# Kernel optimization log

Measured on AMD Instinct MI355X. Metric: run time of the kernel, lower is better.

The kernel has to match this reference:

```python
"""Hybrid bidirectional encoder trunk: DEPTH layers, each a single pre-norm mixer sub-layer.

Each layer: adaLN(c) shift/scale on RMSNorm(x) -> one combined input projection whose
columns are partitioned among four parallel token mixers (A windowed GQA with sink,
B LongNet dilated mixture, C QK-normed dense GQA with 2-D axial rotary, D 2-D
neighbourhood attention with relative bias), each with its own SiLU gate path ->
per-branch projection to D_MODEL -> per-channel sigmoid merge gates (Griffin style)
-> one output projection -> adaLN gate -> residual add. Final RMSNorm.

Inputs: x (BATCH, SEQ, D_MODEL), c (BATCH, D_MODEL); per-layer parameters stacked on a
leading DEPTH axis. Output: (BATCH, SEQ, D_MODEL).
"""
import jax, jax.numpy as jnp
from jax import lax

D_MODEL = 2048
BATCH = 2
SEQ = 8192
DEPTH = 4

HEAD_DIM = 128
ROPE_THETA = 10000.0
GRID_W = 64
BLOCK = 128
EPS = 1e-6
NEG_INF = -1e30
A_HEADS = 4
A_KV = 2
A_WINDOW = 128
B_HEADS = 4
B_KV = 4
B_PATTERNS = ((128, 1), (512, 4), (2048, 16))
C_HEADS = 4
C_KV = 2
D_HEADS = 4
D_KV = 4
NA_ROWS = 8
NA_COLS = 16

MIXER_HEADS = ((A_HEADS, A_KV), (B_HEADS, B_KV), (C_HEADS, C_KV), (D_HEADS, D_KV))
N_BRANCH = 4
BRANCH_W = A_HEADS * HEAD_DIM
IN_COLS = sum((2 * h + 2 * kv) * HEAD_DIM for h, kv in MIXER_HEADS)


def rms_norm(x, g):
    xf = x.astype(jnp.float32)
    y = xf * lax.rsqrt(jnp.mean(xf * xf, axis=-1, keepdims=True) + EPS)
    return (y * g.astype(jnp.float32)).astype(x.dtype)


def rope_tables(pos, dim):
    inv = ROPE_THETA ** (-jnp.arange(0, dim, 2, dtype=jnp.float32) / dim)
    ang = pos.astype(jnp.float32)[:, None] * inv[None, :]
    ang = jnp.concatenate([ang, ang], axis=-1)
    return (jnp.cos(ang), jnp.sin(ang))


def apply_rope(x, cos, sin):
    xf = x.astype(jnp.float32)
    x1, x2 = jnp.split(xf, 2, axis=-1)
    return (xf * cos + jnp.concatenate([-x2, x1], axis=-1) * sin).astype(x.dtype)


def apply_axial_rope(x, cos_r, sin_r, cos_c, sin_c):
    half = x.shape[-1] // 2
    return jnp.concatenate([apply_rope(x[..., :half], cos_r, sin_r),
                            apply_rope(x[..., half:], cos_c, sin_c)], axis=-1)


def column_split_points():
    points, total = [], 0
    for heads, kv in MIXER_HEADS:
        for width in (heads * HEAD_DIM, kv * HEAD_DIM, kv * HEAD_DIM, heads * HEAD_DIM):
            total += width
            points.append(total)
    return points[:-1]


def to_q_heads(t, n_kv):
    b, s, _ = t.shape
    return t.reshape(b, s, n_kv, -1, HEAD_DIM).transpose(0, 2, 3, 1, 4)


def to_kv_heads(t):
    b, s, _ = t.shape
    return t.reshape(b, s, -1, HEAD_DIM).transpose(0, 2, 1, 3)


def merge_heads(y):
    return jnp.moveaxis(y, -2, 1).reshape(y.shape[0], y.shape[-2], -1)


def banded_attention(q, k, v, reach, sink=None):
    """Bidirectional band attention |s - t| <= reach in query blocks of BLOCK.
    q: (N, Hkv, G, L, hd); k, v: (N, Hkv, L, hd). Returns out (N, Hkv, G, L, hd), lse (N, Hkv, G, L).
    sink: optional (Hkv, G) per-head logit added to every softmax denominator."""
    n, hkv, g, length, hd = q.shape
    blk = min(BLOCK, length)
    nb = -(-length // blk)
    lp = nb * blk
    qb = jnp.pad(q, ((0, 0), (0, 0), (0, 0), (0, lp - length), (0, 0))).reshape(n, hkv, g, nb, blk, hd)
    pad_kv = ((0, 0), (0, 0), (reach, lp - length + reach), (0, 0))
    kp = jnp.pad(k, pad_kv)
    vp = jnp.pad(v, pad_kv)
    span = blk + 2 * reach
    idx = jnp.arange(nb)[:, None] * blk + jnp.arange(span)[None, :]
    kband = kp[:, :, idx]
    vband = vp[:, :, idx]
    kpos = (idx - reach)[:, None, :]
    qpos = (jnp.arange(nb)[:, None] * blk + jnp.arange(blk)[None, :])[:, :, None]
    mask = (jnp.abs(qpos - kpos) <= reach) & (kpos >= 0) & (kpos < length)
    s = jnp.einsum('nhgbqd,nhbkd->nhgbqk', qb, kband).astype(jnp.float32) * (hd ** -0.5)
    s = jnp.where(mask, s, NEG_INF)
    m = jnp.max(s, axis=-1)
    if sink is not None:
        sink_b = sink.astype(jnp.float32)[None, :, :, None, None]
        m = jnp.maximum(m, sink_b)
    p = jnp.exp(s - m[..., None])
    den = jnp.sum(p, axis=-1)
    if sink is not None:
        den = den + jnp.exp(sink_b - m)
    o = jnp.einsum('nhgbqk,nhbkd->nhgbqd', p.astype(v.dtype), vband).astype(jnp.float32) / den[..., None]
    o = o.reshape(n, hkv, g, lp, hd)[:, :, :, :length].astype(q.dtype)
    lse = (m + jnp.log(den)).reshape(n, hkv, g, lp)[..., :length]
    return o, lse


def dilated_attention(q, k, v):
    """LongNet-style mixture of dilations, centred windows. q: (B, Hkv, G, S, hd).
    Pattern (window, d): keys at t + j*d, |j*d| <= window/2, gathered by stride as the
    residue-class subsequences; outputs combined with weights proportional to softmax denominators."""
    bsz, hkv, g, seq, hd = q.shape
    outs, lses = [], []
    for window, dil in B_PATTERNS:
        reach = (window // 2) // dil
        length = seq // dil
        qd = q.reshape(bsz, hkv, g, length, dil, hd).transpose(0, 4, 1, 2, 3, 5).reshape(bsz * dil, hkv, g, length, hd)
        kd = k.reshape(bsz, hkv, length, dil, hd).transpose(0, 3, 1, 2, 4).reshape(bsz * dil, hkv, length, hd)
        vd = v.reshape(bsz, hkv, length, dil, hd).transpose(0, 3, 1, 2, 4).reshape(bsz * dil, hkv, length, hd)
        o, lse = banded_attention(qd, kd, vd, reach)
        outs.append(o.reshape(bsz, dil, hkv, g, length, hd).transpose(0, 2, 3, 4, 1, 5).reshape(bsz, hkv, g, seq, hd))
        lses.append(lse.reshape(bsz, dil, hkv, g, length).transpose(0, 2, 3, 4, 1).reshape(bsz, hkv, g, seq))
    w = jax.nn.softmax(jnp.stack(lses, axis=0), axis=0)
    return jnp.sum(w[..., None] * jnp.stack(outs, axis=0).astype(jnp.float32), axis=0).astype(q.dtype)


def dense_block_attention(q, k, v):
    """Full bidirectional GQA swept over BLOCK-query blocks. q: (B, Hkv, G, S, hd); k, v: (B, Hkv, S, hd)."""
    bsz, hkv, g, seq, hd = q.shape
    nb = seq // BLOCK
    qb = jnp.moveaxis(q.reshape(bsz, hkv, g, nb, BLOCK, hd), 3, 0)

    def attend(qi):
        s = jnp.einsum('nhgqd,nhkd->nhgqk', qi, k).astype(jnp.float32) * (hd ** -0.5)
        p = jax.nn.softmax(s, axis=-1)
        return jnp.einsum('nhgqk,nhkd->nhgqd', p.astype(v.dtype), v)

    o = lax.map(attend, qb)
    return jnp.moveaxis(o, 0, 3).reshape(bsz, hkv, g, seq, hd)


def neighbourhood_attention(q, k, v, rel_bias, rows):
    """2-D neighbourhood attention on the (rows, GRID_W) grid with a kr x kc clamped window
    and learned per-head bias over the 2-D offset. q, k, v: (B, H, S, hd); rel_bias: (H, 2*NA_ROWS-1, 2*NA_COLS-1)."""
    bsz, heads, seq, hd = q.shape
    kr = min(NA_ROWS, rows)
    kc = min(NA_COLS, GRID_W)
    qg = q.reshape(bsz, heads, rows, GRID_W, hd)
    kg = k.reshape(bsz, heads, rows, GRID_W, hd)
    vg = v.reshape(bsz, heads, rows, GRID_W, hd)
    r = jnp.arange(rows)
    col = jnp.arange(GRID_W)
    row_start = jnp.clip(r - kr // 2, 0, rows - kr)
    row_idx = row_start[:, None] + jnp.arange(kr)[None, :]
    col_start = jnp.clip(col - kc // 2, 0, GRID_W - kc)
    col_mask = (col[None, :] >= col_start[:, None]) & (col[None, :] < col_start[:, None] + kc)
    kblk = kg[:, :, row_idx].reshape(bsz, heads, rows, kr * GRID_W, hd)
    vblk = vg[:, :, row_idx].reshape(bsz, heads, rows, kr * GRID_W, hd)
    dr = row_idx - r[:, None]
    dc = jnp.clip(col[None, :] - col[:, None], -(NA_COLS - 1), NA_COLS - 1)
    bias = rel_bias[:, (dr + NA_ROWS - 1)[:, None, :, None], (dc + NA_COLS - 1)[None, :, None, :]]
    bias = bias.reshape(heads, rows, GRID_W, kr * GRID_W).astype(jnp.float32)
    mask = jnp.broadcast_to(col_mask[:, None, :], (GRID_W, kr, GRID_W)).reshape(GRID_W, kr * GRID_W)
    s = jnp.einsum('bhrqd,bhrkd->bhrqk', qg, kblk).astype(jnp.float32) * (hd ** -0.5) + bias
    s = jnp.where(mask, s, NEG_INF)
    p = jax.nn.softmax(s, axis=-1)
    o = jnp.einsum('bhrqk,bhrkd->bhrqd', p.astype(v.dtype), vblk)
    return o.reshape(bsz, heads, seq, hd)


def setup_inputs(seed: int = 0) -> dict:
    key = jax.random.key(seed)
    ks = jax.random.split(key, 14)
    nrm = jax.random.normal
    f32 = jnp.float32
    return {
        "x": nrm(ks[0], (BATCH, SEQ, D_MODEL), f32),
        "c": nrm(ks[1], (BATCH, D_MODEL), f32),
        "norm_g": 1.0 + 0.02 * nrm(ks[2], (DEPTH, D_MODEL), f32),
        "w_ada": nrm(ks[3], (DEPTH, D_MODEL, 3 * D_MODEL), f32) * D_MODEL ** -0.5,
        "b_ada": 0.01 * nrm(ks[4], (DEPTH, 3 * D_MODEL), f32),
        "w_in": nrm(ks[5], (DEPTH, D_MODEL, IN_COLS), f32) * D_MODEL ** -0.5,
        "a_sink": nrm(ks[6], (DEPTH, A_HEADS), f32),
        "c_q_norm": 1.0 + 0.02 * nrm(ks[7], (DEPTH, HEAD_DIM), f32),
        "c_k_norm": 1.0 + 0.02 * nrm(ks[8], (DEPTH, HEAD_DIM), f32),
        "d_rel_bias": 0.1 * nrm(ks[9], (DEPTH, D_HEADS, 2 * NA_ROWS - 1, 2 * NA_COLS - 1), f32),
        "w_gate_merge": nrm(ks[10], (DEPTH, D_MODEL, N_BRANCH * D_MODEL), f32) * D_MODEL ** -0.5,
        "w_branch": nrm(ks[11], (DEPTH, N_BRANCH, BRANCH_W, D_MODEL), f32) * BRANCH_W ** -0.5,
        "w_out": nrm(ks[12], (DEPTH, D_MODEL, D_MODEL), f32) * D_MODEL ** -0.5,
        "final_g": 1.0 + 0.02 * nrm(ks[13], (D_MODEL,), f32),
    }


def reference(x, c, norm_g, w_ada, b_ada, w_in, a_sink, c_q_norm, c_k_norm, d_rel_bias, w_gate_merge, w_branch, w_out, final_g):
    bsz, seq, dm = x.shape
    rows = seq // GRID_W
    pos = jnp.arange(seq, dtype=jnp.int32)
    cos1, sin1 = rope_tables(pos, HEAD_DIM)
    axial = rope_tables(pos // GRID_W, HEAD_DIM // 2) + rope_tables(pos % GRID_W, HEAD_DIM // 2)
    split_points = column_split_points()
    cond = jax.nn.silu(c)
    for layer in range(DEPTH):
        shift, scale, gate = jnp.split(cond @ w_ada[layer] + b_ada[layer], 3, axis=-1)
        h = rms_norm(x, norm_g[layer]) * (1.0 + scale[:, None, :]) + shift[:, None, :]
        (qa, ka, va, ga, qb, kb, vb, gb, qc, kc, vc, gc, qd, kd, vd, gd) = jnp.split(h @ w_in[layer], split_points, axis=-1)
        ya, _ = banded_attention(apply_rope(to_q_heads(qa, A_KV), cos1, sin1),
                                 apply_rope(to_kv_heads(ka), cos1, sin1), to_kv_heads(va),
                                 A_WINDOW, a_sink[layer].reshape(A_KV, A_HEADS // A_KV))
        yb = dilated_attention(apply_rope(to_q_heads(qb, B_KV), cos1, sin1),
                               apply_rope(to_kv_heads(kb), cos1, sin1), to_kv_heads(vb))
        yc = dense_block_attention(apply_axial_rope(rms_norm(to_q_heads(qc, C_KV), c_q_norm[layer]), *axial),
                                   apply_axial_rope(rms_norm(to_kv_heads(kc), c_k_norm[layer]), *axial),
                                   to_kv_heads(vc))
        yd = neighbourhood_attention(to_kv_heads(qd), to_kv_heads(kd), to_kv_heads(vd), d_rel_bias[layer], rows)
        branches = jnp.stack([merge_heads(ya) * jax.nn.silu(ga), merge_heads(yb) * jax.nn.silu(gb),
                              merge_heads(yc) * jax.nn.silu(gc), merge_heads(yd) * jax.nn.silu(gd)], axis=2)
        proj = jnp.einsum('bsnw,nwd->bsnd', branches, w_branch[layer])
        merge_gate = jax.nn.sigmoid((h @ w_gate_merge[layer]).reshape(bsz, seq, N_BRANCH, dm))
        x = x + gate[:, None, :] * (jnp.sum(merge_gate * proj, axis=2) @ w_out[layer])
    return rms_norm(x, final_g)
```

## Files before the change

kernel.hip:

```cpp
#include <hip/hip_runtime.h>
#include <hip/hip_bf16.h>
#include <hip/hip_cooperative_groups.h>
#include <cstdio>
#include <cstdint>
#include <cmath>
namespace cg = cooperative_groups;

#define LAS __attribute__((address_space(3)))
typedef unsigned short bf16_t;
typedef short bf16x8 __attribute__((ext_vector_type(8)));
typedef short s16x4 __attribute__((ext_vector_type(4)));
typedef float f32x4 __attribute__((ext_vector_type(4)));
typedef float f32x2 __attribute__((ext_vector_type(2)));
typedef float f32x16 __attribute__((ext_vector_type(16)));
typedef unsigned u32x4 __attribute__((ext_vector_type(4)));
typedef unsigned u32x2 __attribute__((ext_vector_type(2)));

__constant__ float INV64[64] = {1.000000000e+00f, 8.659643531e-01f, 7.498942018e-01f, 6.493816376e-01f, 5.623413324e-01f, 4.869675338e-01f, 4.216965139e-01f, 3.651741147e-01f, 3.162277639e-01f, 2.738419771e-01f, 2.371373773e-01f, 2.053525001e-01f, 1.778279394e-01f, 1.539926529e-01f, 1.333521456e-01f, 1.154781953e-01f, 1.000000015e-01f, 8.659642935e-02f, 7.498942316e-02f, 6.493816525e-02f, 5.623413250e-02f, 4.869675264e-02f, 4.216964915e-02f, 3.651741147e-02f, 3.162277490e-02f, 2.738419548e-02f, 2.371373773e-02f, 2.053525113e-02f, 1.778279431e-02f, 1.539926510e-02f, 1.333521400e-02f, 1.154781971e-02f, 9.999999776e-03f, 8.659643121e-03f, 7.498942316e-03f, 6.493816152e-03f, 5.623413250e-03f, 4.869675264e-03f, 4.216964822e-03f, 3.651741194e-03f, 3.162277630e-03f, 2.738419687e-03f, 2.371373819e-03f, 2.053525066e-03f, 1.778279431e-03f, 1.539926510e-03f, 1.333521446e-03f, 1.154782018e-03f, 1.000000047e-03f, 8.659643354e-04f, 7.498941850e-04f, 6.493816036e-04f, 5.623413017e-04f, 4.869675322e-04f, 4.216965172e-04f, 3.651741135e-04f, 3.162277571e-04f, 2.738419571e-04f, 2.371373703e-04f, 2.053525095e-04f, 1.778279402e-04f, 1.539926598e-04f, 1.333521504e-04f, 1.154782003e-04f};
__constant__ float INV32[32] = {1.000000000e+00f, 7.498942018e-01f, 5.623413324e-01f, 4.216965139e-01f, 3.162277639e-01f, 2.371373773e-01f, 1.778279394e-01f, 1.333521456e-01f, 1.000000015e-01f, 7.498942316e-02f, 5.623413250e-02f, 4.216964915e-02f, 3.162277490e-02f, 2.371373773e-02f, 1.778279431e-02f, 1.333521400e-02f, 9.999999776e-03f, 7.498942316e-03f, 5.623413250e-03f, 4.216964822e-03f, 3.162277630e-03f, 2.371373819e-03f, 1.778279431e-03f, 1.333521446e-03f, 1.000000047e-03f, 7.498941850e-04f, 5.623413017e-04f, 4.216965172e-04f, 3.162277571e-04f, 2.371373703e-04f, 1.778279402e-04f, 1.333521504e-04f};

constexpr int DM = 2048, SEQ = 8192, NB = 2, NTOK = NB * SEQ, DEPTH = 4;
constexpr int INC = 7168, GMC = 8192, N1 = INC + GMC;
constexpr float EPS = 1e-6f;
constexpr int QA = 0, KA = 512, VA = 768, GA = 1024, QB_ = 1536, KB_ = 2048, VB_ = 2560, GB_ = 3072, QC = 3584, KC = 4096, VC = 4352, GC = 4608, QD = 5120, KD = 5632, VD = 6144, GD = 6656;

constexpr size_t WS_WT1 = 0;
constexpr size_t WS_WT2 = WS_WT1 + (size_t)DEPTH * N1 * DM * 2;
constexpr size_t WS_WT3 = WS_WT2 + (size_t)DEPTH * DM * DM * 2;
constexpr size_t WS_H = WS_WT3 + (size_t)DEPTH * DM * DM * 2;
constexpr size_t WS_QKVG = WS_H + (size_t)NTOK * DM * 2;
constexpr size_t WS_MG = WS_QKVG + (size_t)NTOK * INC * 2;
constexpr size_t WS_PO = WS_MG + (size_t)NTOK * GMC * 2;
constexpr size_t WS_PLSE = WS_PO + (size_t)3 * NTOK * 512 * 2;
constexpr size_t WS_ADA = WS_PLSE + (size_t)3 * NTOK * 4 * 4;
constexpr size_t WS_END = WS_ADA + (size_t)DEPTH * NB * 3 * DM * 4;

__device__ __forceinline__ unsigned cvt_pk_bf16(float lo, float hi) { unsigned r; asm volatile("v_cvt_pk_bf16_f32 %0, %1, %2" : "=v"(r) : "v"(lo), "v"(hi)); return r; }
__device__ __forceinline__ float bf_lo(unsigned w) { return __uint_as_float(w << 16); }
__device__ __forceinline__ float bf_hi(unsigned w) { return __uint_as_float(w & 0xffff0000u); }
__device__ __forceinline__ float bf2f(bf16_t v) { return __uint_as_float(((unsigned)v) << 16); }
__device__ __forceinline__ bf16_t f2bf(float f) { return (bf16_t)(cvt_pk_bf16(f, 0.f) & 0xffffu); }
__device__ __forceinline__ float sigmoidf_(float v) { return __builtin_amdgcn_rcpf(1.0f + __expf(-v)); }

namespace pg8 {
constexpr int BM = 256, BK = 64, HALF = 128, HTB = HALF * BK * 2, STAGE_BYTES = 8 * HTB, NXCD = 8, WGM = 8;
__host__ __device__ __forceinline__ int lds_byte(int r, int c) { const int st = (r >> 4) * 2 + (c >> 5), rr = r & 15, cc = c & 31, ob = rr * 64 + cc * 2; return st * 1024 + (ob ^ (((ob >> 9) & 1) << 5)); }
__host__ __device__ __forceinline__ void stage_rc(int b, int& R, int& C) { const int st = b / 1024, sb = b % 1024, swz = sb ^ (((sb >> 9) & 1) << 5); R = (st >> 1) * 16 + swz / 64; C = (st & 1) * 32 + (swz % 64) / 2; }
__host__ __device__ __forceinline__ int perm32(int rho) { const int n = rho >> 4, i = rho & 15; return 8 * (i >> 2) + 4 * n + (i & 3); }

struct Unit { int pm, pn, seg; };
struct Gemm { const bf16_t* A; const bf16_t* Bt; int ld; int kseg; };

struct Order {
    int nM, nN, nwg, G, c, segshift;
    __device__ void init(int M, int N, int G_, int c_, int segshift_) { nM = M / BM; nN = N / BM; nwg = nM * nN; G = G_; c = c_; segshift = segshift_; }
    __device__ bool next(int i, Unit& u) const {
        const long L = (long)(i >> segshift) * G + c; if (L >= nwg) return false;
        int wgid = (int)L; { const int q = nwg / NXCD, r = nwg % NXCD, xcd = wgid % NXCD, off = wgid / NXCD; wgid = (xcd < r ? xcd * (q + 1) : r * (q + 1) + (xcd - r) * q) + off; }
        const int nig = WGM * nN, gid = wgid / nig, fm = gid * WGM, gsz = (nM - fm) < WGM ? (nM - fm) : WGM;
        u.pm = fm + ((wgid % nig) % gsz); u.pn = (wgid % nig) / gsz; u.seg = i & ((1 << segshift) - 1); return true;
    }
};


__host__ __device__ __forceinline__ int g1_row(int n) {
    const bool rope = (n < 768) || (n >= 1536 && n < 2560);
    if (!rope) return n;
    const int hb = n & ~127, d = n & 127, dd = d & 63;
    return hb + 8 * (dd >> 2) + (dd & 3) + ((d >> 6) << 2);
}
struct EpiG1 {
    static constexpr bool PERM = true;
    bf16_t* qkvg; bf16_t* mg;
    __device__ __forceinline__ bool zero_after(const Unit&) const { return true; }
    __device__ __forceinline__ void operator()(f32x4 (&acc)[2][2][4][2], const Unit& u, int wr, int wc, int fr, int fq) const {
        const int row0 = u.pm * BM + wr * 64 + fr; const int pn = u.pn;
        if (pn <= 2 || (pn >= 6 && pn <= 9)) {
            const int g4 = (4 * wc + fq) * 4;
            const f32x4 inv = *(const f32x4*)(INV64 + g4);
#pragma unroll
            for (int ai = 0; ai < 2; ++ai)
#pragma unroll
                for (int m = 0; m < 4; ++m) { const int row = row0 + ai * HALF + m * 16; const float pos = (float)(row & (SEQ - 1));
                    bf16_t* rowp = qkvg + (size_t)row * INC + pn * BM + g4;
                    f32x4 cs, sn;
#pragma unroll
                    for (int e = 0; e < 4; ++e) { const float ang = pos * inv[e]; double rev = (double)ang * 0.15915494309189535; rev -= __builtin_rint(rev);
                        const float fr_ = (float)rev; sn[e] = __builtin_amdgcn_sinf(fr_); cs[e] = __builtin_amdgcn_cosf(fr_); }
#pragma unroll
                    for (int bj = 0; bj < 2; ++bj) { const f32x4 a = acc[ai][bj][m][0], b = acc[ai][bj][m][1];
                        const f32x4 oa = a * cs - b * sn, ob = b * cs + a * sn;
                        u32x2 wa, wb; wa.x = cvt_pk_bf16(oa[0], oa[1]); wa.y = cvt_pk_bf16(oa[2], oa[3]); wb.x = cvt_pk_bf16(ob[0], ob[1]); wb.y = cvt_pk_bf16(ob[2], ob[3]);
                        *(u32x2*)(rowp + bj * HALF) = wa; *(u32x2*)(rowp + bj * HALF + 64) = wb; } }
            return;
        }
        int mode, ldc, colt; bf16_t* base;
        if (pn < 28) { base = qkvg; ldc = INC; colt = pn * BM; mode = (pn == 4 || pn == 5 || pn == 12 || pn == 13 || pn == 18 || pn == 19 || pn == 26 || pn == 27) ? 1 : 0; }
        else { base = mg; ldc = GMC; colt = (pn - 28) * BM; mode = 2; }
        const int col0 = colt + wc * 32 + 8 * fq;
#pragma unroll
        for (int ai = 0; ai < 2; ++ai)
#pragma unroll
            for (int m = 0; m < 4; ++m) { bf16_t* rowp = base + (size_t)(row0 + ai * HALF + m * 16) * ldc + col0;
#pragma unroll
                for (int bj = 0; bj < 2; ++bj) { f32x4 v0 = acc[ai][bj][m][0], v1 = acc[ai][bj][m][1];
                    if (mode != 0) {
#pragma unroll
                        for (int e = 0; e < 4; ++e) { const float s0 = sigmoidf_(v0[e]), s1 = sigmoidf_(v1[e]); v0[e] = (mode == 1) ? v0[e] * s0 : s0; v1[e] = (mode == 1) ? v1[e] * s1 : s1; }
                    }
                    u32x4 w; w.x = cvt_pk_bf16(v0[0], v0[1]); w.y = cvt_pk_bf16(v0[2], v0[3]); w.z = cvt_pk_bf16(v1[0], v1[1]); w.w = cvt_pk_bf16(v1[2], v1[3]);
                    *(u32x4*)(rowp + bj * HALF) = w; } }
    }
};
struct EpiG2 {
    static constexpr bool PERM = true;
    const bf16_t* mg; bf16_t* out;
    __device__ __forceinline__ bool zero_after(const Unit& u) const { return u.seg == 3; }
    __device__ __forceinline__ void operator()(f32x4 (&acc)[2][2][4][2], const Unit& u, int wr, int wc, int fr, int fq) const {
// ... 272 lines not shown
#define SWRITE(b, i) do { *(LAS bf16x8*)(V_lds + (b) * SHM_V + vst0) = sr_[i].vs0;          \
    *(LAS bf16x8*)(V_lds + (b) * SHM_V + vst1) = sr_[i].vs1; int kc = sc * 2;               \
    *(LAS bf16x8*)(K_lds + (b) * SHM_K + KSWZ(sr, kc)) = sr_[i].ks0;                       \
    *(LAS bf16x8*)(K_lds + (b) * SHM_K + KSWZ(32 + sr, kc)) = sr_[i].ks1; } while (0)
#define SWAIT() do { if constexpr (SD == 2) asm volatile("s_waitcnt vmcnt(4)" ::: "memory"); else asm volatile("s_waitcnt vmcnt(0)" ::: "memory"); } while (0)
#define RESC(a) do { if (__any((a) < 1.f)) { if (hi == 0) al_l[r32] = (a); asm volatile("s_waitcnt lgkmcnt(0)" ::: "memory"); \
    for (int d = 0; d < 4; ++d) for (int r = 0; r < 16; ++r) o[d][r] *= al_l[crow(r, hi)]; } } while (0)
  f32x16 pA0, pA1, pB0, pB1; float mnA, mnB, alA, alB; bf16x8 pa0, pa1, pa2, pa3;
  constexpr int SE = 0, SO = SD - 1;
  SLOAD(SE, 0); asm volatile("s_waitcnt vmcnt(0)" ::: "memory"); SWRITE(0, SE); __syncthreads();
  qkt(pA0, pA1, K_lds, qr, r32, hi); mask.apply(pA0, pA1, 0, wid, r32, hi); partialSM(pA0, pA1, m_reg, mnA, alA);
  SLOAD(SO, KVBLK); if constexpr (SD == 2) { if (2 < NT) SLOAD(SE, 2 * KVBLK); }
  SWAIT(); SWRITE(1, SO); __syncthreads();
  for (int j = 1; j + 1 < NT; j += 2) {
    SBAR(); qkt(pB0, pB1, K_lds + SHM_K, qr, r32, hi);
    finishSM(pA0, pA1, alA, l_reg, pa0, pa1, pa2, pa3); SBAR();
    SLOAD(SO, (j + SD) * KVBLK); SBAR();
    pv_d0(o, vb0, pa0, pa1, pa2, pa3); mask.apply(pB0, pB1, j, wid, r32, hi); partialSM(pB0, pB1, m_reg, mnB, alB);
    __syncthreads(); SWAIT(); SWRITE(0, SE);
    RESC(alB); __syncthreads();
    SBAR(); qkt(pA0, pA1, K_lds, qr, r32, hi);
    finishSM(pB0, pB1, alB, l_reg, pa0, pa1, pa2, pa3); SBAR();
    if (SD == 1 || j + 3 < NT) SLOAD(SE, (j + 1 + SD) * KVBLK); SBAR();
    pv_d0(o, vb0 + (int)SHM_V, pa0, pa1, pa2, pa3); mask.apply(pA0, pA1, j + 1, wid, r32, hi); partialSM(pA0, pA1, m_reg, mnA, alA);
    __syncthreads(); SWAIT(); SWRITE(1, SO);
    RESC(alA); __syncthreads();
  }
  SBAR(); qkt(pB0, pB1, K_lds + SHM_K, qr, r32, hi);
  finishSM(pA0, pA1, alA, l_reg, pa0, pa1, pa2, pa3); SBAR();
  pv_d0(o, vb0, pa0, pa1, pa2, pa3); mask.apply(pB0, pB1, NT - 1, wid, r32, hi); partialSM(pB0, pB1, m_reg, mnB, alB);
  __syncthreads(); RESC(alB);
  finishSM(pB0, pB1, alB, l_reg, pa0, pa1, pa2, pa3); SBAR();
  pv_d0(o, vb0 + (int)SHM_V, pa0, pa1, pa2, pa3);
  if (hi == 0) { li_l[r32] = l_reg; out.lse(wid * QBLK + r32, m_reg, l_reg); } asm volatile("s_waitcnt lgkmcnt(0)" ::: "memory");
  float rli[16];
#pragma unroll
  for (int r = 0; r < 16; ++r) rli[r] = __builtin_amdgcn_rcpf(li_l[crow(r, hi)]);
  LAS float* stg = (LAS float*)(lds + STG_OFF + wid * STG_WAVE);
#pragma unroll
  for (int half = 0; half < 2; ++half) {
#pragma unroll
    for (int r = 0; r < 16; ++r) {
      stg[crow(r, hi) * STG_STRIDE + r32] = o[half * 2][r] * rli[r]; stg[crow(r, hi) * STG_STRIDE + 32 + r32] = o[half * 2 + 1][r] * rli[r]; }
    asm volatile("s_waitcnt lgkmcnt(0)" ::: "memory");
#pragma unroll
    for (int i = 0; i < 8; ++i) { const int row = i * 4 + (lane >> 4), c4 = (lane & 15) * 4;
      const f32x4 v = *(const LAS f32x4*)(stg + row * STG_STRIDE + c4);
      out.store4(wid * QBLK + row, half * 64 + c4, v); }
    asm volatile("s_waitcnt lgkmcnt(0)" ::: "memory");
  }
#undef SLOAD
#undef SWRITE
#undef SWAIT
#undef RESC
}
}

#ifndef PH_A
#define PH_A 1
#endif
#ifndef PH_B
#define PH_B 1
#endif
#ifndef PH_C
#define PH_C 1
#endif
#ifndef PH_D
#define PH_D 1
#endif
#ifndef PH_G1
#define PH_G1 1
#endif
#ifndef PH_G2
#define PH_G2 1
#endif
#ifndef PH_G3
#define PH_G3 1
#endif

#ifndef PROBE
#define PROBE 0
#endif
#define REPS(k) ((PROBE == (k)) ? 2 : 1)
#define GSYNC() do { grid.sync(); if (PROBE == 1) grid.sync(); } while (0)

struct Params {
  const float *x, *c, *norm_g, *w_ada, *b_ada, *w_in, *a_sink, *c_q_norm, *c_k_norm, *d_rel_bias, *w_gm, *w_branch, *w_out, *final_g;
  float* out; unsigned char* ws;
};
constexpr int LDS_BYTES = 147456;

__device__ __forceinline__ float wave_sum(float v) {
#pragma unroll
  for (int o = 1; o < 64; o <<= 1) v += __shfl_xor(v, o);
  return v;
}
template <bool G1PERM>
__device__ __forceinline__ void transpose_item(const float* __restrict__ W, int N, bf16_t* __restrict__ WT, int dpitch, int row_off, int coff, LAS float* scr, int item, int lane) {
  const int nblk = N / 32, kb = item / nblk, nb = item % nblk, k0 = 64 * kb, n0 = 32 * nb;
#pragma unroll 8
  for (int i = 0; i < 32; ++i) { const int kk = 2 * i + (lane >> 5); scr[kk * 33 + (lane & 31)] = W[(size_t)(k0 + kk) * N + n0 + (lane & 31)]; }
  asm volatile("s_waitcnt lgkmcnt(0)" ::: "memory");
  const int c = lane & 7;
#pragma unroll
  for (int j = 0; j < 4; ++j) { const int n = (lane >> 3) + 8 * j; const LAS float* s = scr + (8 * c) * 33 + n;
    u32x4 o; o.x = cvt_pk_bf16(s[0 * 33], s[1 * 33]); o.y = cvt_pk_bf16(s[2 * 33], s[3 * 33]); o.z = cvt_pk_bf16(s[4 * 33], s[5 * 33]); o.w = cvt_pk_bf16(s[6 * 33], s[7 * 33]);
    const int orow = G1PERM ? pg8::g1_row(n0 + n) : (n0 + n);
    *(u32x4*)(WT + (size_t)(row_off + orow) * dpitch + coff + k0 + 8 * c) = o; }
  asm volatile("s_waitcnt lgkmcnt(0)" ::: "memory");
}

__global__ void __launch_bounds__(512) mega_fwd(Params p) {
  extern __shared__ __attribute__((aligned(16))) unsigned char lds_raw[];
  LAS unsigned char* lds = (LAS unsigned char*)lds_raw;
  cg::grid_group grid = cg::this_grid();
  const int G = gridDim.x, cb = blockIdx.x, NGW = G * 8;
#define PHASE_IDS int tid = threadIdx.x; asm volatile("" : "+v"(tid)); const int lane = tid & 63, wave = __builtin_amdgcn_readfirstlane(tid >> 6), gw = cb * 8 + wave; (void)lane; (void)gw;
  unsigned char* ws = p.ws;
  bf16_t* WT1 = (bf16_t*)(ws + WS_WT1); bf16_t* WT2 = (bf16_t*)(ws + WS_WT2); bf16_t* WT3 = (bf16_t*)(ws + WS_WT3);
  bf16_t* HB = (bf16_t*)(ws + WS_H); bf16_t* YB = HB; bf16_t* QKVG = (bf16_t*)(ws + WS_QKVG); bf16_t* MERGED = QKVG; bf16_t* MG = (bf16_t*)(ws + WS_MG);
  bf16_t* PO = (bf16_t*)(ws + WS_PO); float* PLSE = (float*)(ws + WS_PLSE); float* ADA = (float*)(ws + WS_ADA);

  for (int rep = 0; rep < REPS(4); ++rep) {
    PHASE_IDS
    __syncthreads();
    LAS float* sc = (LAS float*)lds; LAS float* red = (LAS float*)(lds + 16384);
    for (int i = tid; i < NB * DM; i += 512) { const float v = p.c[i]; sc[i] = v * sigmoidf_(v); }
    __syncthreads();
    for (int u = cb; u < DEPTH * 96; u += G) {
      const int l = u / 96, jb = u % 96, col = jb * 64 + lane;
      const float* W = p.w_ada + (size_t)l * DM * (3 * DM) + col;
      float a0 = 0.f, a1 = 0.f; const int k0 = wave * 256;
#pragma unroll 8
      for (int k = 0; k < 256; ++k) { const float w = W[(size_t)(k0 + k) * (3 * DM)]; a0 += sc[k0 + k] * w; a1 += sc[DM + k0 + k] * w; }
      red[(wave * 2 + 0) * 64 + lane] = a0; red[(wave * 2 + 1) * 64 + lane] = a1;
      __syncthreads();
      if (tid < 128) { const int b = tid >> 6, cc = tid & 63; float s = 0.f;
#pragma unroll
        for (int w = 0; w < 8; ++w) s += red[(w * 2 + b) * 64 + cc];
        ADA[(size_t)(l * NB + b) * (3 * DM) + jb * 64 + cc] = s + p.b_ada[l * 3 * DM + jb * 64 + cc]; }
      __syncthreads();
    }
    __syncthreads();
    LAS float* scr = (LAS float*)(lds + wave * 16384);
    constexpr int I_IN = 32 * (INC / 32), I_GM = 32 * (GMC / 32), I_BR = 4 * 8 * 64, I_OUT = 32 * 64, I_L = I_IN + I_GM + I_BR + I_OUT;
    for (int it = gw; it < DEPTH * I_L; it += NGW) {
      const int l = it / I_L; int r = it % I_L;
      if (r < I_IN) { transpose_item<true>(p.w_in + (size_t)l * DM * INC, INC, WT1 + (size_t)l * N1 * DM, DM, 0, 0, scr, r, lane); continue; } r -= I_IN;
      if (r < I_GM) { transpose_item<false>(p.w_gm + (size_t)l * DM * GMC, GMC, WT1 + (size_t)l * N1 * DM, DM, INC, 0, scr, r, lane); continue; } r -= I_GM;
      if (r < I_BR) { const int n = r / 512; transpose_item<false>(p.w_branch + (size_t)(l * 4 + n) * 512 * DM, DM, WT2 + (size_t)l * DM * DM, DM, 0, n * 512, scr, r % 512, lane); continue; } r -= I_BR;
      transpose_item<false>(p.w_out + (size_t)l * DM * DM, DM, WT3 + (size_t)l * DM * DM, DM, 0, 0, scr, r, lane);
    }
  }
  GSYNC();

#pragma unroll 1
  for (int l = 0; l < DEPTH; ++l) {
    const float* xin = (l == 0) ? p.x : p.out;
    for (int rep = 0; rep < REPS(4); ++rep) { PHASE_IDS
    for (int row = gw; row < NTOK; row += NGW) {
      const int b = row >> 13;
      const f32x4* xr = (const f32x4*)(xin + (size_t)row * DM) + lane;
      f32x4 v[8]; float ss = 0.f;
#pragma unroll
      for (int j = 0; j < 8; ++j) { v[j] = xr[64 * j]; ss += (v[j].x * v[j].x + v[j].y * v[j].y) + (v[j].z * v[j].z + v[j].w * v[j].w); }
      const float rstd = rsqrtf(wave_sum(ss) * (1.f / DM) + EPS);
      const float* ad = ADA + (size_t)(l * NB + b) * (3 * DM);
      u32x2* o8 = (u32x2*)(HB + (size_t)row * DM) + lane;
#pragma unroll
      for (int j = 0; j < 8; ++j) { const int col = (64 * j + lane) * 4;
        const f32x4 g = *(const f32x4*)(p.norm_g + l * DM + col), sh = *(const f32x4*)(ad + col), scl = *(const f32x4*)(ad + DM + col);
        const f32x4 y = (v[j] * rstd * g) * (scl + 1.0f) + sh;
        u32x2 w; w.x = cvt_pk_bf16(y.x, y.y); w.y = cvt_pk_bf16(y.z, y.w); o8[64 * j] = w; }
    } }
    GSYNC();
#if PH_G1
    for (int rep = 0; rep < REPS(2); ++rep) { pg8::Gemm g{HB, WT1 + (size_t)l * N1 * DM, DM, DM}; pg8::Order S; S.init(NTOK, N1, G, cb, 0);
      pg8::EpiG1 E{QKVG, MG}; pg8::gemm_phase<pg8::EpiG1>(lds, g, S, E); }
#endif
    GSYNC();
    for (int rep = 0; rep < REPS(3); ++rep) { PHASE_IDS
    for (int it0 = gw; it0 < NTOK * 2; it0 += 4 * NGW) {
      const int l16 = lane & 15, sub = lane >> 4;
      int e0; const float* inv;
      if (l16 < 8) { e0 = 4 * l16; inv = INV32 + e0; } else { e0 = 64 + 4 * (l16 - 8); inv = INV32 + (e0 - 64); }
      const f32x4 iv = *(const f32x4*)inv;
      u32x2 ra[4], rb[4]; bf16_t* bp[4]; bool act[4];
#pragma unroll
      for (int k = 0; k < 4; ++k) { const int it = it0 + k * NGW; const int tok = it >> 1, isk = it & 1;
        act[k] = (it < NTOK * 2) && (isk == 0 || sub < 2);
        bp[k] = QKVG + (size_t)(act[k] ? tok : 0) * INC + (isk ? KC : QC) + (act[k] ? sub : 0) * 128 + e0;
        ra[k] = *(const u32x2*)bp[k]; rb[k] = *(const u32x2*)(bp[k] + 32); }
#pragma unroll
      for (int k = 0; k < 4; ++k) { const int it = it0 + k * NGW; const int tok = it >> 1, isk = it & 1, s = tok & (SEQ - 1);
        const float pos = (l16 < 8) ? (float)(s >> 6) : (float)(s & 63);
        float a[4] = {bf_lo(ra[k].x), bf_hi(ra[k].x), bf_lo(ra[k].y), bf_hi(ra[k].y)}, b[4] = {bf_lo(rb[k].x), bf_hi(rb[k].x), bf_lo(rb[k].y), bf_hi(rb[k].y)};
        float ss = (a[0] * a[0] + a[1] * a[1]) + (a[2] * a[2] + a[3] * a[3]) + (b[0] * b[0] + b[1] * b[1]) + (b[2] * b[2] + b[3] * b[3]);
        ss += __shfl_xor(ss, 1); ss += __shfl_xor(ss, 2); ss += __shfl_xor(ss, 4); ss += __shfl_xor(ss, 8);
        const float rstd = rsqrtf(ss * (1.f / 128.f) + EPS); const float* wn = (isk ? p.c_k_norm : p.c_q_norm) + l * 128 + e0;
        const f32x4 wa_ = *(const f32x4*)wn, wb_ = *(const f32x4*)(wn + 32);
        float oa[4], ob[4];
#pragma unroll
        for (int j = 0; j < 4; ++j) { const float av = a[j] * rstd * wa_[j], bv = b[j] * rstd * wb_[j];
          const float ang = pos * iv[j]; double rev = (double)ang * 0.15915494309189535; rev -= __builtin_rint(rev);
          const float fr = (float)rev, sn = __builtin_amdgcn_sinf(fr), cs = __builtin_amdgcn_cosf(fr);
          oa[j] = av * cs - bv * sn; ob[j] = bv * cs + av * sn; }
        u32x2 wa, wb; wa.x = cvt_pk_bf16(oa[0], oa[1]); wa.y = cvt_pk_bf16(oa[2], oa[3]); wb.x = cvt_pk_bf16(ob[0], ob[1]); wb.y = cvt_pk_bf16(ob[2], ob[3]);
        if (act[k]) { *(u32x2*)bp[k] = wa; *(u32x2*)(bp[k] + 32) = wb; } }
    }
    for (int u = cb; u < 1280; u += G) {
#if PH_A
      if (u < 256) {
        const int b = u >> 7, hq = (u >> 5) & 3, qb = u & 31, q0 = qb * 256;
        int lo = q0 - 128; if (lo < 0) lo = 0; int hi = q0 + 384; if (hi > SEQ) hi = SEQ;
        const size_t t0 = (size_t)b * SEQ + q0, k0 = (size_t)b * SEQ + lo;
        att::MaskBand mk{lo - q0, 128}; att::OutGated og{YB + t0 * DM + 0 * 512 + hq * 128, QKVG + t0 * INC + GA + hq * 128};
        att::attn_unit(QKVG + t0 * INC + QA + hq * 128, QKVG + k0 * INC + KA + (hq >> 1) * 128, QKVG + k0 * INC + VA + (hq >> 1) * 128, INC, INC, (hi - lo) >> 6,
                       p.a_sink[l * 4 + hq] * (1.0f / att::SCALE), 1.0f, mk, og, (LAS char*)lds);
      } else
#endif
#if PH_B
      if (u >= 256 && u < 1024) {
        const int v = u - 256, pt = v >> 8, b = (v >> 7) & 1, h = (v >> 5) & 3, blk = v & 31;
        const int dsh = 2 * pt, dil = 1 << dsh, L = SEQ >> dsh, bpr = L >> 8;
        const int r = blk / bpr, lb = blk % bpr, l0 = lb * 256;
        int lo = l0 - 64; if (lo < 0) lo = 0; int hi = l0 + 320; if (hi > L) hi = L;
        if (((hi - lo) >> 6) & 1) { if (lo == 0) hi += 64; else lo -= 64; }
        const size_t t0 = (size_t)b * SEQ + r + (size_t)dil * l0, k0 = (size_t)b * SEQ + r + (size_t)dil * lo;
        att::MaskBand mk{lo - l0, 64}; att::OutPartial op{PO + ((size_t)pt * NTOK + t0) * 512 + h * 128, PLSE + ((size_t)pt * NTOK + t0) * 4 + h, dil};
        att::attn_unit(QKVG + t0 * INC + QB_ + h * 128, QKVG + k0 * INC + KB_ + h * 128, QKVG + k0 * INC + VB_ + h * 128, INC * dil, INC * dil, (hi - lo) >> 6,
                       att::MFLOOR, 0.0f, mk, op, (LAS char*)lds);
      } else
#endif
#if PH_D
      if (u >= 1024) {
        const int v = u - 1024, b = v >> 7, h = (v >> 5) & 3, blk = v & 31, r0 = blk * 4;
        int lo = r0 - 4; lo = lo < 0 ? 0 : (lo > 120 ? 120 : lo); int hi = r0 + 3 - 4; hi = (hi < 0 ? 0 : (hi > 120 ? 120 : hi)) + 8;
        if ((hi - lo) & 1) { if (hi < 128) hi += 1; else lo -= 1; }
        LAS float* tab = (LAS float*)(lds + att::TAB_OFF);
        __syncthreads();
        for (int i = tid; i < 15 * 128; i += 512) { const int dr = i >> 7, dc = (i & 127) - 63;
          tab[i] = (dc >= -15 && dc <= 15) ? p.d_rel_bias[(size_t)(l * 4 + h) * 465 + dr * 31 + dc + 15] * (1.0f / att::SCALE) : 0.f; }
        __syncthreads();
        const size_t t0 = (size_t)b * SEQ + r0 * 64, k0 = (size_t)b * SEQ + lo * 64;
        att::MaskNA mk{r0, lo, tab}; att::OutGated og{YB + t0 * DM + 3 * 512 + h * 128, QKVG + t0 * INC + GD + h * 128};
        att::attn_unit<att::MaskNA, att::OutGated, 1>(QKVG + t0 * INC + QD + h * 128, QKVG + k0 * INC + KD + h * 128, QKVG + k0 * INC + VD + h * 128, INC, INC, hi - lo,
                       att::MFLOOR, 0.0f, mk, og, (LAS char*)lds);
      }
#endif
      {}
    } }
    GSYNC();
    for (int rep = 0; rep < REPS(4); ++rep) { PHASE_IDS
    for (int tok = gw; tok < NTOK; tok += NGW) {
      const int h = lane >> 4, c8 = (lane & 15) * 8;
      const float l0 = PLSE[((size_t)0 * NTOK + tok) * 4 + h], l1 = PLSE[((size_t)1 * NTOK + tok) * 4 + h], l2 = PLSE[((size_t)2 * NTOK + tok) * 4 + h];
      const float mx = fmaxf(l0, fmaxf(l1, l2)); float w0 = __expf(l0 - mx), w1 = __expf(l1 - mx), w2 = __expf(l2 - mx); const float rs = 1.0f / (w0 + w1 + w2); w0 *= rs; w1 *= rs; w2 *= rs;
      const u32x4 o0 = *(const u32x4*)(PO + ((size_t)0 * NTOK + tok) * 512 + h * 128 + c8), o1 = *(const u32x4*)(PO + ((size_t)1 * NTOK + tok) * 512 + h * 128 + c8), o2 = *(const u32x4*)(PO + ((size_t)2 * NTOK + tok) * 512 + h * 128 + c8);
      const u32x4 gg = *(const u32x4*)(QKVG + (size_t)tok * INC + GB_ + h * 128 + c8);
      u32x4 y;
#define CMB(F) cvt_pk_bf16((w0 * bf_lo(o0.F) + w1 * bf_lo(o1.F) + w2 * bf_lo(o2.F)) * bf_lo(gg.F), (w0 * bf_hi(o0.F) + w1 * bf_hi(o1.F) + w2 * bf_hi(o2.F)) * bf_hi(gg.F))
      y.x = CMB(x); y.y = CMB(y); y.z = CMB(z); y.w = CMB(w);
#undef CMB
      *(u32x4*)(YB + (size_t)tok * DM + 1 * 512 + h * 128 + c8) = y;
    } }
#if PH_C
    for (int rep = 0; rep < REPS(3) * REPS(6); ++rep)
    for (int u = cb; u < 256; u += G) {
      const int xcd = u & 7, idx = u >> 3, pair = xcd >> 1, b = pair >> 1, kvh = pair & 1, hq = kvh * 2 + (xcd & 1), q0 = idx * 256;
      const size_t t0 = (size_t)b * SEQ + q0, k0 = (size_t)b * SEQ;
      att::MaskNone mk; att::OutGated og{YB + t0 * DM + 2 * 512 + hq * 128, QKVG + t0 * INC + GC + hq * 128};
      att::attn_unit(QKVG + t0 * INC + QC + hq * 128, QKVG + k0 * INC + KC + kvh * 128, QKVG + k0 * INC + VC + kvh * 128, INC, INC, SEQ / 64,
                     att::MFLOOR, 0.0f, mk, og, (LAS char*)lds);
    }
#endif
    GSYNC();
#if PH_G2
    for (int rep = 0; rep < REPS(5); ++rep) { pg8::Gemm g{YB, WT2 + (size_t)l * DM * DM, DM, 512}; pg8::Order S; S.init(NTOK, DM, G, cb, 2);
      pg8::EpiG2 E{MG, MERGED}; pg8::gemm_phase<pg8::EpiG2>(lds, g, S, E); }
#endif
    GSYNC();
#if PH_G3
    for (int rep = 0; rep < REPS(7); ++rep) { pg8::Gemm g{MERGED, WT3 + (size_t)l * DM * DM, DM, DM}; pg8::Order S; S.init(NTOK, DM, G, cb, 0);
      pg8::EpiG3 E{xin, (PROBE == 7 && rep == 0) ? (float*)MG : p.out, ADA + (size_t)(l * NB) * (3 * DM) + 2 * DM}; pg8::gemm_phase<pg8::EpiG3>(lds, g, S, E); }
#endif
    GSYNC();
  }
  { PHASE_IDS
  for (int row = gw; row < NTOK; row += NGW) {
    f32x4* xr = (f32x4*)(p.out + (size_t)row * DM) + lane;
    f32x4 v[8]; float ss = 0.f;
#pragma unroll
    for (int j = 0; j < 8; ++j) { v[j] = xr[64 * j]; ss += (v[j].x * v[j].x + v[j].y * v[j].y) + (v[j].z * v[j].z + v[j].w * v[j].w); }
    const float rstd = rsqrtf(wave_sum(ss) * (1.f / DM) + EPS);
#pragma unroll
    for (int j = 0; j < 8; ++j) { const f32x4 g = *(const f32x4*)(p.final_g + (64 * j + lane) * 4); xr[64 * j] = v[j] * rstd * g; }
  } }
}

extern "C" void kernel_launch(void* const* d_in, const int* in_sizes, int n_in, void* d_out, int out_size, void* d_ws, size_t ws_size, hipStream_t stream) {
  static int grid_blocks = 0;
  if (grid_blocks == 0) {
    if (n_in != 14 || out_size != NTOK * DM || ws_size < WS_END) { fprintf(stderr, "kernel_launch: unexpected shapes (n_in %d out %d ws %zu need %zu)\n", n_in, out_size, ws_size, (size_t)WS_END); grid_blocks = -1; return; }
    int dev = 0, cus = 0, per_cu = 0;
    hipGetDevice(&dev); hipDeviceGetAttribute(&cus, hipDeviceAttributeMultiprocessorCount, dev);
    if (hipFuncSetAttribute((const void*)mega_fwd, hipFuncAttributeMaxDynamicSharedMemorySize, LDS_BYTES) != hipSuccess) { fprintf(stderr, "kernel_launch: hipFuncSetAttribute failed\n"); grid_blocks = -1; return; }
    hipOccupancyMaxActiveBlocksPerMultiprocessor(&per_cu, (const void*)mega_fwd, 512, LDS_BYTES);
    (void)hipGetLastError();
    if (per_cu < 1) per_cu = 1;
    grid_blocks = cus * 1;
  }
  if (grid_blocks < 0) return;
  Params p{};
  p.x = (const float*)d_in[0]; p.c = (const float*)d_in[1]; p.norm_g = (const float*)d_in[2]; p.w_ada = (const float*)d_in[3]; p.b_ada = (const float*)d_in[4];
  p.w_in = (const float*)d_in[5]; p.a_sink = (const float*)d_in[6]; p.c_q_norm = (const float*)d_in[7]; p.c_k_norm = (const float*)d_in[8]; p.d_rel_bias = (const float*)d_in[9];
  p.w_gm = (const float*)d_in[10]; p.w_branch = (const float*)d_in[11]; p.w_out = (const float*)d_in[12]; p.final_g = (const float*)d_in[13];
  p.out = (float*)d_out; p.ws = (unsigned char*)d_ws;
  void* args[] = {&p};
  hipError_t e = hipLaunchCooperativeKernel((const void*)mega_fwd, dim3(grid_blocks), dim3(512), args, LDS_BYTES, stream);
  if (e != hipSuccess) fprintf(stderr, "cooperative launch failed: %s (grid %d)\n", hipGetErrorString(e), grid_blocks);
}
```

Measured before the change: 8.097 ms.

## Replace cooperative grid sync with hierarchical per-XCD atomic barrier

Replaces cg grid.sync() between phases with a custom two-level barrier. Blocks first gather per XCD (identified via the hardware XCC id register), then one leader per XCD joins a top-level counter, with generation counters and a spin timeout. The aim is to reduce cross-die atomic contention and barrier latency across the many phase syncs in the persistent kernel. It adds a memset of the barrier area before each launch, and a timeout path that could break out of a barrier early and risk correctness.

```diff
diff --git a/kernel.hip b/kernel.hip
--- a/kernel.hip
+++ b/kernel.hip
@@ -33,7 +33,8 @@
 constexpr size_t WS_PO = WS_MG + (size_t)NTOK * GMC * 2;
 constexpr size_t WS_PLSE = WS_PO + (size_t)3 * NTOK * 512 * 2;
 constexpr size_t WS_ADA = WS_PLSE + (size_t)3 * NTOK * 4 * 4;
-constexpr size_t WS_END = WS_ADA + (size_t)DEPTH * NB * 3 * DM * 4;
+constexpr size_t WS_BAR = WS_ADA + (size_t)DEPTH * NB * 3 * DM * 4;
+constexpr size_t WS_END = WS_BAR + 16384;
 
 __device__ __forceinline__ unsigned cvt_pk_bf16(float lo, float hi) { unsigned r; asm volatile("v_cvt_pk_bf16_f32 %0, %1, %2" : "=v"(r) : "v"(lo), "v"(hi)); return r; }
 __device__ __forceinline__ float bf_lo(unsigned w) { return __uint_as_float(w << 16); }
@@ -472,13 +473,81 @@
 #define PROBE 0
 #endif
 #define REPS(k) ((PROBE == (k)) ? 2 : 1)
-#define GSYNC() do { grid.sync(); if (PROBE == 1) grid.sync(); } while (0)
+#define GSYNC() do { xcd_barrier(xbar); if (PROBE == 1) xcd_barrier(xbar); } while (0)
+
+#define XB_TMO      128
+#define XB_XCNT(j)  (256  + 64 * (j))
+#define XB_XSUB(j)  (1280 + 64 * (j))
+#define XB_XGEN(j)  (2304 + 64 * (j))
+#define XB_TOP      3328
+#define XB_TOPGEN   3392
+#define XCD_BAR_WORDS 3456
+#define XB_SPIN_CAP (1u << 18)
+
+__device__ __forceinline__ unsigned xb_ld(unsigned* p)              { return __hip_atomic_load(p, __ATOMIC_RELAXED, __HIP_MEMORY_SCOPE_AGENT); }
+__device__ __forceinline__ unsigned xb_add(unsigned* p, unsigned v) { return __hip_atomic_fetch_add(p, v, __ATOMIC_RELAXED, __HIP_MEMORY_SCOPE_AGENT); }
+__device__ __forceinline__ unsigned xb_xcc_id() { return (unsigned)__builtin_amdgcn_s_getreg((3 << 11) | 20) & 0xFu; }
+#define XB_SPIN(cond, bar) do { unsigned _sp = 0; while (cond) { __builtin_amdgcn_s_sleep(1); \
+    if ((++_sp & 255u) == 0u) { if (xb_ld(&(bar)[XB_TMO])) break; if (_sp > XB_SPIN_CAP) { atomicAdd(&(bar)[XB_TMO], 1u); break; } } } } while (0)
+
+struct XcdBarrier {
+    unsigned* bar; unsigned x;
+    volatile LAS unsigned* st;
+};
+
+__device__ __forceinline__ XcdBarrier xcd_barrier_post(unsigned* bar, volatile LAS unsigned* st) {
+    XcdBarrier b; b.bar = bar; b.x = xb_xcc_id(); b.st = st;
+    if (threadIdx.x == 0) (void)xb_add(&bar[XB_XCNT(b.x)], 1u);
+    return b;
+}
+__device__ __forceinline__ void xcd_barrier_complete(unsigned* bar, unsigned x, unsigned& nloc, unsigned& nx) {
+    const unsigned G = gridDim.x * gridDim.y * gridDim.z;
+    unsigned sum, cnt, mine, sp = 0u;
+    for (;;) {
+        sum = 0u; cnt = 0u; mine = 0u;
+#pragma unroll
+        for (unsigned j = 0; j < 16; ++j) { const unsigned c = xb_ld(&bar[XB_XCNT(j)]); sum += c; cnt += (c > 0u) ? 1u : 0u; mine = (j == x) ? c : mine; }
+        if (sum == G) break;
+        __builtin_amdgcn_s_sleep(1);
+        if ((++sp & 255u) == 0u) { if (xb_ld(&bar[XB_TMO])) break; if (sp > XB_SPIN_CAP) { atomicAdd(&bar[XB_TMO], 1u); break; } }
+    }
+    nloc = mine > 0u ? mine : 1u; nx = cnt > 0u ? cnt : 1u;
+}
+
+__device__ __forceinline__ void xcd_barrier(const XcdBarrier& b) {
+    asm volatile("s_waitcnt vmcnt(0)" ::: "memory");
+    __syncthreads();
+    if (threadIdx.x == 0) {
+        unsigned* bar = b.bar;
+        __builtin_amdgcn_s_waitcnt(0);
+        unsigned nloc = b.st[0], nx = b.st[1];
+        if (nloc == 0u) { xcd_barrier_complete(bar, b.x, nloc, nx); b.st[0] = nloc; b.st[1] = nx; }
+        const unsigned old = xb_add(&bar[XB_XSUB(b.x)], 1u);
+        const unsigned gen = old / nloc;
+        if (old + 1u == (gen + 1u) * nloc) {
+            __builtin_amdgcn_fence(__ATOMIC_RELEASE, "agent");
+            asm volatile("s_waitcnt vmcnt(0)" ::: "memory");
+            const unsigned og = xb_add(&bar[XB_TOP], 1u);
+            const unsigned tg = og / nx;
+            if (og + 1u == (tg + 1u) * nx) xb_add(&bar[XB_TOPGEN], 1u);
+            else XB_SPIN(xb_ld(&bar[XB_TOPGEN]) == tg, bar);
+            __builtin_amdgcn_fence(__ATOMIC_ACQUIRE, "agent");
+            xb_add(&bar[XB_XGEN(b.x)], 1u);
+            asm volatile("s_waitcnt vmcnt(0)" ::: "memory");
+        } else {
+            XB_SPIN(xb_ld(&bar[XB_XGEN(b.x)]) == gen, bar);
+            __builtin_amdgcn_fence(__ATOMIC_ACQUIRE, "agent");
+            asm volatile("s_waitcnt vmcnt(0)" ::: "memory");
+        }
+    }
+    __syncthreads();
+}
 
 struct Params {
   const float *x, *c, *norm_g, *w_ada, *b_ada, *w_in, *a_sink, *c_q_norm, *c_k_norm, *d_rel_bias, *w_gm, *w_branch, *w_out, *final_g;
   float* out; unsigned char* ws;
 };
-constexpr int LDS_BYTES = 147456;
+constexpr int LDS_BYTES = 147456, XST_OFF = 146432;
 
 __device__ __forceinline__ float wave_sum(float v) {
 #pragma unroll
@@ -505,6 +574,10 @@
   LAS unsigned char* lds = (LAS unsigned char*)lds_raw;
   cg::grid_group grid = cg::this_grid();
   const int G = gridDim.x, cb = blockIdx.x, NGW = G * 8;
+  volatile LAS unsigned* xst = (volatile LAS unsigned*)(lds + XST_OFF);
+  if (threadIdx.x < 2) xst[threadIdx.x] = 0u;
+  __syncthreads();
+  const XcdBarrier xbar = xcd_barrier_post((unsigned*)(p.ws + WS_BAR), xst);
 #define PHASE_IDS int tid = threadIdx.x; asm volatile("" : "+v"(tid)); const int lane = tid & 63, wave = __builtin_amdgcn_readfirstlane(tid >> 6), gw = cb * 8 + wave; (void)lane; (void)gw;
   unsigned char* ws = p.ws;
   bf16_t* WT1 = (bf16_t*)(ws + WS_WT1); bf16_t* WT2 = (bf16_t*)(ws + WS_WT2); bf16_t* WT3 = (bf16_t*)(ws + WS_WT3);
@@ -542,7 +615,7 @@
       transpose_item<false>(p.w_out + (size_t)l * DM * DM, DM, WT3 + (size_t)l * DM * DM, DM, 0, 0, scr, r, lane);
     }
   }
-  GSYNC();
+  grid.sync();
 
 #pragma unroll 1
   for (int l = 0; l < DEPTH; ++l) {
@@ -701,6 +774,7 @@
     grid_blocks = cus * 1;
   }
   if (grid_blocks < 0) return;
+  if (hipMemsetAsync((char*)d_ws + WS_BAR, 0, 16384, stream) != hipSuccess) { fprintf(stderr, "kernel_launch: memset failed\n"); return; }
   Params p{};
   p.x = (const float*)d_in[0]; p.c = (const float*)d_in[1]; p.norm_g = (const float*)d_in[2]; p.w_ada = (const float*)d_in[3]; p.b_ada = (const float*)d_in[4];
   p.w_in = (const float*)d_in[5]; p.a_sink = (const float*)d_in[6]; p.c_q_norm = (const float*)d_in[7]; p.c_k_norm = (const float*)d_in[8]; p.d_rel_bias = (const float*)d_in[9];
```

Result: faster. 7.781 ms (-3.9%).
